# Performance work log

Hardware: AMD Instinct MI355X
Metric: run time of the kernel (lower is better)

## Reference

```python
"""Hybrid streaming-encoder trunk: 2 layers of parallel head groups (Hymba-style).

Each layer applies pre-RMSNorm, then ONE combined input projection whose columns
are split between two token-mixer head groups:
  A) multi-scale retention (RetNet), chunkwise-recurrent form, chunk-causal
  B) differential attention (Diff-Transformer) with ALiBi and a block-causal chunk mask
Each group has a SiLU gate path of its own width (Mamba-block style widening).
The gated group outputs are concatenated and sent through ONE output projection,
then added to the residual. 16 learned meta tokens are prepended, and a final
RMSNorm is applied. The meta tokens are dropped from the output.

Inputs:  x (BATCH, SEQ, D_MODEL) float32 plus per-layer parameters stacked on a
         leading DEPTH axis.
Output:  (BATCH, SEQ, D_MODEL)
"""
import jax, jax.numpy as jnp
from jax import lax
import numpy as np

D_MODEL = 2048
BATCH = 4
SEQ = 2048
DEPTH = 2

CHUNK = 64
N_META = 16
FRONT_PAD = CHUNK - N_META
Q_BLOCK = 128
EPS = 1e-6

RET_WIDTH = D_MODEL // 2
RET_DV = 128
RET_HEADS = RET_WIDTH // RET_DV
RET_DK = 128
RET_QK = RET_HEADS * RET_DK

DIFF_WIDTH = D_MODEL // 2
DIFF_DH = 64
DIFF_DV = 2 * DIFF_DH
DIFF_HEADS = DIFF_WIDTH // DIFF_DV
DIFF_QK = DIFF_HEADS * 2 * DIFF_DH

MIX_WIDTH = RET_WIDTH + DIFF_WIDTH
IN_SIZES = [RET_QK, RET_QK, RET_WIDTH, RET_WIDTH, DIFF_QK, DIFF_QK, DIFF_WIDTH, DIFF_WIDTH]
IN_WIDTH = sum(IN_SIZES)


def rms_norm(x, g):
    xf = x.astype(jnp.float32)
    y = xf * lax.rsqrt(jnp.mean(xf * xf, axis=-1, keepdims=True) + EPS)
    return (y * g).astype(x.dtype)


def head_layer_norm(o, g):
    B, L, H, E = o.shape
    of = o.astype(jnp.float32)
    mu = jnp.mean(of, axis=-1, keepdims=True)
    var = jnp.mean((of - mu) ** 2, axis=-1, keepdims=True)
    y = ((of - mu) * lax.rsqrt(var + EPS)).reshape(B, L, H * E)
    return (y * g).astype(o.dtype)


def head_rms_norm(o, g):
    B, L, H, E = o.shape
    of = o.astype(jnp.float32)
    y = (of * lax.rsqrt(jnp.mean(of * of, axis=-1, keepdims=True) + EPS)).reshape(B, L, H * E)
    return (y * g).astype(o.dtype)


def retention(q, k, v, valid):
    B, L, H, DK = q.shape
    DV = v.shape[-1]
    N = L // CHUNK
    log_g = jnp.log(1.0 - 2.0 ** (-5.0 - jnp.arange(H, dtype=jnp.float32)))
    k = k * (valid[None, :, None, None].astype(k.dtype) * (DK ** -0.5))
    qc = q.reshape(B, N, CHUNK, H, DK)
    kc = k.reshape(B, N, CHUNK, H, DK)
    vc = v.reshape(B, N, CHUNK, H, DV)
    idx = jnp.arange(CHUNK, dtype=jnp.float32)
    dist = jnp.abs(idx[:, None] - idx[None, :])
    dmat = jnp.exp(log_g[:, None, None] * dist).astype(v.dtype)
    s = jnp.einsum('bnthd,bnshd->bnhts', qc, kc) * dmat
    intra = jnp.einsum('bnhts,bnshe->bnthe', s, vc)
    zeta = jnp.exp(log_g[:, None] * (CHUNK - 1 - idx)[None, :]).astype(v.dtype)
    kv = jnp.einsum('bnshd,hs,bnshe->bnhde', kc, zeta, vc)
    chunk_decay = jnp.exp(log_g * CHUNK).astype(v.dtype)[None, :, None, None]

    def step(state, kv_n):
        return chunk_decay * state + kv_n, state

    init = jnp.zeros((B, H, DK, DV), kv.dtype)
    _, prev = lax.scan(step, init, jnp.moveaxis(kv, 1, 0))
    prev = jnp.moveaxis(prev, 0, 1)
    xi = jnp.exp(log_g[:, None] * (idx + 1.0)[None, :]).astype(v.dtype)
    cross = jnp.einsum('bnthd,bnhde,ht->bnthe', qc, prev, xi)
    return (intra + cross).reshape(B, L, H, DV)


def diff_attention(q, k, v, valid, lam):
    B, L, H, _, DH = q.shape
    nb = L // Q_BLOCK
    slopes = 2.0 ** (-8.0 * jnp.arange(1, H + 1, dtype=jnp.float32) / H)
    kpos = jnp.arange(L)
    kchunk = kpos // CHUNK
    qb_all = jnp.moveaxis(q.reshape(B, nb, Q_BLOCK, H, 2, DH), 1, 0)
    starts = jnp.arange(nb, dtype=jnp.int32) * Q_BLOCK
    scale = DH ** -0.5

    def block(args):
        qb, start = args
        qpos = start + jnp.arange(Q_BLOCK, dtype=jnp.int32)
        dist = jnp.abs(qpos[:, None] - kpos[None, :]).astype(jnp.float32)
        bias = -slopes[:, None, None] * dist
        allowed = (kchunk[None, :] <= (qpos // CHUNK)[:, None]) & valid[None, :]
        s = jnp.einsum('bqhcd,bkhcd->bhcqk', qb, k).astype(jnp.float32) * scale
        s = jnp.where(allowed[None, None, None], s + bias[None, :, None], -jnp.inf)
        p = jax.nn.softmax(s, axis=-1)
        a = p[:, :, 0] - lam * p[:, :, 1]
        return jnp.einsum('bhqk,bkhe->bqhe', a.astype(v.dtype), v)

    o = lax.map(block, (qb_all, starts))
    return jnp.moveaxis(o, 0, 1).reshape(B, L, H, v.shape[-1])


def hybrid_layer(h, valid, g_norm, w_in, w_out, g_ret, g_diff, lq1, lk1, lq2, lk2, lam_init):
    B, L, _ = h.shape
    u = rms_norm(h, g_norm)
    proj = u @ w_in
    offs = np.cumsum(IN_SIZES)[:-1].tolist()
    rq, rk, rv, rgate, dq, dk, dv, dgate = jnp.split(proj, offs, axis=-1)
    r = retention(rq.reshape(B, L, RET_HEADS, RET_DK), rk.reshape(B, L, RET_HEADS, RET_DK),
                  rv.reshape(B, L, RET_HEADS, RET_DV), valid)
    r = head_layer_norm(r, g_ret) * jax.nn.silu(rgate)
    lam = (jnp.exp(jnp.sum(lq1.astype(jnp.float32) * lk1.astype(jnp.float32)))
           - jnp.exp(jnp.sum(lq2.astype(jnp.float32) * lk2.astype(jnp.float32))) + lam_init)
    d = diff_attention(dq.reshape(B, L, DIFF_HEADS, 2, DIFF_DH), dk.reshape(B, L, DIFF_HEADS, 2, DIFF_DH),
                       dv.reshape(B, L, DIFF_HEADS, DIFF_DV), valid, lam)
    d = head_rms_norm(d, g_diff) * (1.0 - lam_init) * jax.nn.silu(dgate)
    y = jnp.concatenate([r, d], axis=-1) @ w_out
    return h + y


def setup_inputs(seed: int = 0) -> dict:
    key = jax.random.key(seed)
    ks = jax.random.split(key, 13)
    f32 = jnp.float32
    return {
        'x': jax.random.normal(ks[0], (BATCH, SEQ, D_MODEL), f32),
        'meta_tokens': jax.random.normal(ks[1], (N_META, D_MODEL), f32),
        'norm_g': 1.0 + 0.01 * jax.random.normal(ks[2], (DEPTH, D_MODEL), f32),
        'w_in': jax.random.normal(ks[3], (DEPTH, D_MODEL, IN_WIDTH), f32) * D_MODEL ** -0.5,
        'w_out': jax.random.normal(ks[4], (DEPTH, MIX_WIDTH, D_MODEL), f32) * MIX_WIDTH ** -0.5,
        'ret_norm_g': 1.0 + 0.01 * jax.random.normal(ks[5], (DEPTH, RET_WIDTH), f32),
        'diff_norm_g': 1.0 + 0.01 * jax.random.normal(ks[6], (DEPTH, DIFF_WIDTH), f32),
        'lambda_q1': 0.1 * jax.random.normal(ks[7], (DEPTH, DIFF_DH), f32),
        'lambda_k1': 0.1 * jax.random.normal(ks[8], (DEPTH, DIFF_DH), f32),
        'lambda_q2': 0.1 * jax.random.normal(ks[9], (DEPTH, DIFF_DH), f32),
        'lambda_k2': 0.1 * jax.random.normal(ks[10], (DEPTH, DIFF_DH), f32),
        'final_norm_g': 1.0 + 0.01 * jax.random.normal(ks[11], (D_MODEL,), f32),
    }


def reference(x, meta_tokens, norm_g, w_in, w_out, ret_norm_g, diff_norm_g,
              lambda_q1, lambda_k1, lambda_q2, lambda_k2, final_norm_g):
    B, S, D = x.shape
    total = CHUNK + S
    Lp = -(-total // Q_BLOCK) * Q_BLOCK
    meta = jnp.broadcast_to(meta_tokens[None].astype(x.dtype), (B, N_META, D))
    h = jnp.concatenate([jnp.zeros((B, FRONT_PAD, D), x.dtype), meta, x,
                         jnp.zeros((B, Lp - total, D), x.dtype)], axis=1)
    pos = jnp.arange(Lp)
    valid = (pos >= FRONT_PAD) & (pos < total)
    for i in range(DEPTH):
        lam_init = 0.8 - 0.6 * float(np.exp(-0.3 * i))
        h = hybrid_layer(h, valid, norm_g[i], w_in[i], w_out[i], ret_norm_g[i], diff_norm_g[i],
                         lambda_q1[i], lambda_k1[i], lambda_q2[i], lambda_k2[i], lam_init)
    h = rms_norm(h, final_norm_g)
    return h[:, CHUNK:CHUNK + S]
```

## Files before the change

### kernel.hip

```cpp
#include <hip/hip_runtime.h>
#include <hip/hip_cooperative_groups.h>
#include <cstdio>
namespace cg = cooperative_groups;

typedef unsigned short bf16_t;
typedef short bf16x8 __attribute__((ext_vector_type(8)));
typedef short s16x4 __attribute__((ext_vector_type(4)));
typedef float f32x4 __attribute__((ext_vector_type(4)));
typedef float f32x2 __attribute__((ext_vector_type(2)));
typedef unsigned u32x4 __attribute__((ext_vector_type(4)));
typedef unsigned u32x2 __attribute__((ext_vector_type(2)));
typedef __bf16 bf16x2_t __attribute__((ext_vector_type(2)));
#define DI __device__ __forceinline__
#define LAS __attribute__((address_space(3)))
#define MFMA16(a, b, c) __builtin_amdgcn_mfma_f32_16x16x32_bf16((a), (b), (c), 0, 0, 0)

constexpr int LROW = 2112;
constexpr int MROWS = 4 * LROW;
constexpr int DM = 2048;
constexpr int NIN = 8192;
constexpr int NCH = 33;
constexpr float LOG2E = 1.4426950408889634f;
constexpr int SMEM_BYTES = 147456 + 64;

struct Params {
  const float *x, *meta, *norm_g, *w_in, *w_out, *ret_g, *diff_g, *lq1, *lk1, *lq2, *lk2, *fin_g;
  float* out;
  bf16_t *WinT, *WoutT, *hb, *proj, *T, *mix, *ST;
  float *h, *ss, *lam, *P2;
  unsigned* ctr;
  unsigned* bar;
};

DI Params load_params() {
  const Params __attribute__((address_space(4)))* q = (const Params __attribute__((address_space(4)))*)__builtin_amdgcn_kernarg_segment_ptr();
  asm volatile("" : "+s"(q));
  Params r; __builtin_memcpy(&r, (const void*)q, sizeof(Params)); return r;
}
DI unsigned pk2(float a, float b) { f32x2 v = {a, b}; bf16x2_t r = __builtin_convertvector(v, bf16x2_t); return __builtin_bit_cast(unsigned, r); }
DI float bf2f(unsigned v16) { return __uint_as_float(v16 << 16); }
DI float bflo(unsigned u) { return __uint_as_float(u << 16); }
DI float bfhi(unsigned u) { return __uint_as_float(u & 0xffff0000u); }
DI int opaque_tid() { int t = threadIdx.x; asm volatile("" : "+v"(t)); return t; }
#define EXP2(x) __builtin_amdgcn_exp2f(x)
DI float xmax16(float x) { const u32x2 r = __builtin_amdgcn_permlane16_swap(__float_as_uint(x), __float_as_uint(x), false, false); return fmaxf(__uint_as_float(r[0]), __uint_as_float(r[1])); }
DI float xmax32(float x) { const u32x2 r = __builtin_amdgcn_permlane32_swap(__float_as_uint(x), __float_as_uint(x), false, false); return fmaxf(__uint_as_float(r[0]), __uint_as_float(r[1])); }
DI float silu(float v) { return v * __builtin_amdgcn_rcpf(1.f + __expf(-v)); }

DI int lds_byte(int r, int c) { int st = (r >> 4) * 2 + (c >> 5), rr = r & 15, cc = c & 31, ob = rr * 64 + cc * 2; return st * 1024 + (ob ^ (((ob >> 9) & 1) << 5)); }
DI int perm32(int rho) { const int n = rho >> 4, i = rho & 15; return 8 * (i >> 2) + 4 * n + (i & 3); }
DI void stage_rc(int b, int& R, int& C) { int st = b / 1024, sb = b % 1024, swz = sb ^ (((sb >> 9) & 1) << 5); R = (st >> 1) * 16 + swz / 64; C = (st & 1) * 32 + (swz % 64) / 2; }

DI void prep_weights(const Params& p, LAS unsigned char* lds, int ubeg, int uend, int wgi, int wgn, bool do_lam) {
  const int tid = opaque_tid();
  const int NTOT = uend;
  const int lrow = tid >> 6, c4 = (tid & 63) * 4;
  f32x4 r[8];
#define PREP_DECODE(u) const float* src; bf16_t* dst; int N; const float* g; int kt, ntile; \
    { const int _l = (u) >= 1280 ? 1 : 0, _v = (u) - _l * 1280; \
      if (_v < 1024) { kt = _v >> 5; ntile = _v & 31; src = p.w_in + (size_t)_l * DM * NIN; dst = p.WinT + (size_t)_l * NIN * DM; N = NIN; g = p.norm_g + _l * DM; } \
      else { const int q = _v - 1024; kt = q >> 3; ntile = q & 7; src = p.w_out + (size_t)_l * DM * DM; dst = p.WoutT + (size_t)_l * DM * DM; N = DM; g = nullptr; } } \
    const int k0 = kt * 64, n0 = ntile * 256;
#define PREP_LOAD(u) do { PREP_DECODE(u) (void)dst; _Pragma("unroll") for (int i = 0; i < 8; ++i) { const int kk = lrow + 8 * i; \
    const f32x4 v = *(const f32x4*)(src + (size_t)(k0 + kk) * N + n0 + c4); const float gg = g ? g[k0 + kk] : 1.f; r[i] = v * gg; } } while (0)
  int u = ubeg + wgi;
  if (u < NTOT) PREP_LOAD(u);
  for (; u < NTOT; u += wgn) {
#pragma unroll
    for (int i = 0; i < 8; ++i) *(LAS f32x4*)(lds + ((lrow + 8 * i) * 260 + c4) * 4) = r[i];
    __syncthreads();
    const int un = u + wgn;
    if (un < NTOT) PREP_LOAD(un);
    {
      PREP_DECODE(u) (void)src; (void)N; (void)g;
      const int n = tid >> 1, kh = (tid & 1) * 32;
      bf16_t* op = dst + (size_t)(n0 + n) * DM + k0 + kh;
#pragma unroll
      for (int q = 0; q < 4; ++q) {
        float f[8];
#pragma unroll
        for (int j = 0; j < 8; ++j) f[j] = *(const LAS float*)(lds + ((kh + q * 8 + j) * 260 + n) * 4);
        const u32x4 o = {pk2(f[0], f[1]), pk2(f[2], f[3]), pk2(f[4], f[5]), pk2(f[6], f[7])};
        *(u32x4*)(op + q * 8) = o;
      }
    }
    __syncthreads();
  }
#undef PREP_DECODE
#undef PREP_LOAD
  if (do_lam && blockIdx.x == 0 && tid < 64) {
    for (int l = 0; l < 2; ++l) {
      float a = p.lq1[l * 64 + tid] * p.lk1[l * 64 + tid], b = p.lq2[l * 64 + tid] * p.lk2[l * 64 + tid];
#pragma unroll
      for (int off = 32; off >= 1; off >>= 1) { a += __shfl_xor(a, off); b += __shfl_xor(b, off); }
      float li = 0.8f - 0.6f * expf(-0.3f * (float)l);
      if (tid == 0) p.lam[l] = expf(a) - expf(b) + li;
    }
  }
}

template <int MODE> DI void rownorm(const Params& p) {
  const int tid = opaque_tid(); const int wave = tid >> 6, lane = tid & 63;
  const int nw = gridDim.x * 8;
  for (int row = (MODE == 1 ? 8192 : 0) + blockIdx.x * 8 + wave; row < MROWS; row += nw) {
    const int b = row / LROW, pos = row - b * LROW;
    if (MODE == 2 && pos < 64) continue;
    const float* src;
    if (MODE <= 1) src = pos < 48 ? nullptr : (pos < 64 ? p.meta + (size_t)(pos - 48) * DM : p.x + ((size_t)b * 2048 + (pos - 64)) * DM);
    else src = p.h + (size_t)row * DM;
    float4 v[8]; float ss = 0.f;
#pragma unroll
    for (int i = 0; i < 8; ++i) {
      v[i] = src ? *(const float4*)(src + i * 256 + lane * 4) : make_float4(0.f, 0.f, 0.f, 0.f);
      if (MODE != 0 && row >= 8192) {
#pragma unroll
        for (int s = 0; s < 8; ++s) { const float4 q = *(const float4*)(p.P2 + ((size_t)s * 256 + (row - 8192)) * DM + i * 256 + lane * 4); v[i].x += q.x; v[i].y += q.y; v[i].z += q.z; v[i].w += q.w; }
      }
      ss += v[i].x * v[i].x + v[i].y * v[i].y + v[i].z * v[i].z + v[i].w * v[i].w;
    }
#pragma unroll
    for (int off = 32; off >= 1; off >>= 1) ss += __shfl_xor(ss, off);
    const float rs = rsqrtf(ss * (1.f / 2048.f) + 1e-6f);
    if (MODE < 2) {
#pragma unroll
      for (int i = 0; i < 8; ++i) {
        if (MODE == 1) *(float4*)(p.h + (size_t)row * DM + i * 256 + lane * 4) = v[i];
        uint2 o; o.x = pk2(v[i].x, v[i].y); o.y = pk2(v[i].z, v[i].w);
        *(uint2*)(p.hb + (size_t)row * DM + i * 256 + lane * 4) = o;
      }
      if (lane == 0) p.ss[(MODE == 0 ? 0 : 1) * MROWS + row] = ss;
    } else {
      float* dst = p.out + ((size_t)b * 2048 + (pos - 64)) * DM;
#pragma unroll
      for (int i = 0; i < 8; ++i) {
        float4 g = *(const float4*)(p.fin_g + i * 256 + lane * 4);
        float4 o; o.x = v[i].x * rs * g.x; o.y = v[i].y * rs * g.y; o.z = v[i].z * rs * g.z; o.w = v[i].w * rs * g.w;
        *(float4*)(dst + i * 256 + lane * 4) = o;
      }
    }
  }
}

constexpr int GK = 2048, GBK = 64, GHALF = 128, GHTB = GHALF * GBK * 2;
constexpr size_t TSTEP = (size_t)256 * GK * 2;
struct Unit { int mt, nt, tr, k0, nkt, nb; };

template <class Epi, class Sched>
DI void gemm_phase(LAS unsigned char* lds, const Sched& S, const Epi& E) {
  const int tid = opaque_tid(), wid = __builtin_amdgcn_readfirstlane(tid >> 6), lane = tid & 63, wr = wid >> 2, wc = wid & 3, fr = lane & 15, fq = lane >> 4;
  constexpr int K = GK;
  unsigned voffA[2], dperm;
#pragma unroll
  for (int i = 0; i < 2; ++i) { int R, C; stage_rc(tid * 16 + i * 8192, R, C); voffA[i] = (unsigned)(R * K + C) * 2u;
    if (i == 0) dperm = (unsigned)((perm32(R & 31) - (R & 31)) * K * 2); }
  const size_t kstep = (size_t)(GBK * 2);
  const size_t hstep = (size_t)GHALF * K * 2;
  const unsigned ldsw = (unsigned)wid * 1024u;
  const int aoff = lds_byte(wr * 64 + fr, fq * 8), boff = lds_byte(wc * 32 + fr, fq * 8);
#define G_SA(b, h) (((b) * 2 + (h)) * GHTB)
#define G_SB(b, h) ((4 + (b) * 2 + (h)) * GHTB)
#define G_STAGE(bufoff, gbase, voff) do { _Pragma("unroll") for (int _i = 0; _i < 2; ++_i) \
    __builtin_amdgcn_global_load_lds((const unsigned*)((const char*)(gbase) + voff[_i]), (LAS unsigned*)(lds + (bufoff) + ldsw + _i * 8192), 16, 0, 0); } while (0)
#define G_LDA(dst, b, h) do { _Pragma("unroll") for (int m = 0; m < 4; ++m) _Pragma("unroll") for (int k = 0; k < 2; ++k) dst[m][k] = *(const LAS bf16x8*)(lds + G_SA(b, h) + aoff + m * 2048 + k * 1024); } while (0)
#define G_LDB(dst, b, h) do { _Pragma("unroll") for (int n = 0; n < 2; ++n) _Pragma("unroll") for (int k = 0; k < 2; ++k) dst[n][k] = *(const LAS bf16x8*)(lds + G_SB(b, h) + boff + n * 2048 + k * 1024); } while (0)
#define G_MMA(ai, bj, At, Bx) do { __builtin_amdgcn_s_setprio(1); _Pragma("unroll") for (int m = 0; m < 4; ++m) _Pragma("unroll") for (int n = 0; n < 2; ++n) _Pragma("unroll") for (int k = 0; k < 2; ++k) \
    acc[ai][bj][m][n] = MFMA16(Bx[n][k], At[m][k], acc[ai][bj][m][n]); __builtin_amdgcn_s_setprio(0); } while (0)
#define G_WAIT_V(n) asm volatile("s_waitcnt vmcnt(" #n ")" ::: "memory")
#define G_WAIT_L(n) asm volatile("s_waitcnt lgkmcnt(" #n ")" ::: "memory")
#define G_BAR __builtin_amdgcn_s_barrier()
#define G_SCHED __builtin_amdgcn_sched_barrier(0)
  Unit cur, nxt; int ui = 0;
  if (!S.next(0, cur)) return;
  f32x4 acc[2][2][4][2];
  E.init(acc, cur, wr, wc, fr, fq);
  bf16x8 At[4][2], B0[2][2], B1[2][2];
  const char* cA = S.pa(cur); const char* cB = S.pb(cur);
  { const unsigned ds0 = cur.nb ? 0u : dperm; const unsigned vb[2] = {voffA[0] + ds0, voffA[1] + ds0};
  G_STAGE(G_SB(0, 0), cB, vb); G_STAGE(G_SA(0, 0), cA, voffA); G_STAGE(G_SB(0, 1), cB + hstep, vb); G_STAGE(G_SA(0, 1), cA + hstep, voffA);
  if (wr == 1) G_BAR;
  G_WAIT_V(4); G_BAR;
  G_STAGE(G_SB(1, 0), cB + kstep, vb); G_STAGE(G_SA(1, 0), cA + kstep, voffA); G_STAGE(G_SB(1, 1), cB + hstep + kstep, vb); }
  G_WAIT_V(6); G_BAR;
  for (;;) {
    const bool has_next = S.next(ui + 1, nxt);
    if (!has_next) nxt = cur;
    const char* nA = has_next ? S.pa(nxt) : cA; const char* nB = has_next ? S.pb(nxt) : cB;
    const int nt = cur.nkt;
    for (int t = 0; t < nt; t += 2) {
      const bool last = (t == nt - 2);
      const char* a1 = cA + (size_t)(t + 1) * kstep;
      const char* a2 = last ? nA : cA + (size_t)(t + 2) * kstep; const char* b2 = last ? nB : cB + (size_t)(t + 2) * kstep;
      const char* a3 = a2 + kstep; const char* b3 = b2 + kstep;
      const bool nbs = last ? (nxt.nb != 0) : (cur.nb != 0);
      const unsigned ds = nbs ? 0u : dperm; const unsigned vb[2] = {voffA[0] + ds, voffA[1] + ds};
      G_LDB(B0, 0, 0); G_SCHED; G_LDA(At, 0, 0); G_STAGE(G_SA(1, 1), a1 + hstep, voffA);
      G_WAIT_L(8); G_BAR; G_WAIT_L(0); G_MMA(0, 0, At, B0); G_BAR; G_SCHED;
      G_LDB(B1, 0, 1); G_STAGE(G_SB(0, 0), b2, vb);
      G_BAR; G_WAIT_L(0); G_MMA(0, 1, At, B1); G_BAR;
      G_LDA(At, 0, 1); G_STAGE(G_SA(0, 0), a2, voffA);
      G_BAR; G_WAIT_L(0); G_MMA(1, 0, At, B0); G_BAR; G_SCHED;
      G_STAGE(G_SB(0, 1), b2 + hstep, vb);
      G_WAIT_V(6); G_BAR; G_MMA(1, 1, At, B1); G_BAR;
      G_LDB(B0, 1, 0); G_SCHED; G_LDA(At, 1, 0); G_STAGE(G_SA(0, 1), a2 + hstep, voffA);
      G_WAIT_L(8); G_BAR; G_WAIT_L(0); G_MMA(0, 0, At, B0); G_BAR; G_SCHED;
      G_LDB(B1, 1, 1); G_STAGE(G_SB(1, 0), b3, vb);
      G_BAR; G_WAIT_L(0); G_MMA(0, 1, At, B1); G_BAR;
      G_LDA(At, 1, 1); G_STAGE(G_SA(1, 0), a3, voffA);
      G_BAR; G_WAIT_L(0); G_MMA(1, 0, At, B0); G_BAR; G_SCHED;
      G_STAGE(G_SB(1, 1), b3 + hstep, vb);
      G_WAIT_V(6); G_BAR; G_MMA(1, 1, At, B1); G_BAR;
    }
    { const int t2 = opaque_tid() & 63; E(acc, cur, wr, wc, t2 & 15, t2 >> 4); }
    if (!has_next) break;
    cur = nxt; cA = nA; cB = nB; ++ui;
    E.init(acc, cur, wr, wc, fr, fq);
  }
  G_WAIT_V(0);
  if (wr == 0) G_BAR;
  G_BAR;
}

#define XB_TMO      128
#define XB_XCNT(j)  (256  + 64 * (j))
#define XB_XSUB(j)  (1280 + 64 * (j))
#define XB_XGEN(j)  (2304 + 64 * (j))
#define XB_TOP      3328
#define XB_TOPGEN   3392
#define XCD_BAR_WORDS 3456
#define XB_SPIN_CAP (1u << 18)
DI unsigned xb_ld(unsigned* p) { return __hip_atomic_load(p, __ATOMIC_RELAXED, __HIP_MEMORY_SCOPE_AGENT); }
DI unsigned xb_add(unsigned* p, unsigned v) { return __hip_atomic_fetch_add(p, v, __ATOMIC_RELAXED, __HIP_MEMORY_SCOPE_AGENT); }
DI unsigned xb_xcc_id() { return (unsigned)__builtin_amdgcn_s_getreg((3 << 11) | 20) & 0xFu; }
#define XB_SPIN(cond, bar) do { unsigned _sp = 0; while (cond) { __builtin_amdgcn_s_sleep(1); \
    if ((++_sp & 255u) == 0u) { if (xb_ld(&(bar)[XB_TMO])) break; if (_sp > XB_SPIN_CAP) { atomicAdd(&(bar)[XB_TMO], 1u); break; } } } } while (0)
struct XcdBarrier { unsigned* bar; unsigned x; volatile LAS unsigned* st; };
DI XcdBarrier xcd_barrier_post(unsigned* bar, volatile LAS unsigned* st) {
  XcdBarrier b; b.bar = bar; b.x = xb_xcc_id(); b.st = st;
  if (threadIdx.x == 0) (void)xb_add(&bar[XB_XCNT(b.x)], 1u);
  return b;
}
DI void xcd_barrier_complete(unsigned* bar, unsigned x, unsigned& nloc, unsigned& nx) {
  const unsigned G = gridDim.x * gridDim.y * gridDim.z;
  unsigned sum, cnt, mine, sp = 0u;
  for (;;) {
    sum = 0u; cnt = 0u; mine = 0u;
#pragma unroll
    for (unsigned j = 0; j < 16; ++j) { const unsigned c = xb_ld(&bar[XB_XCNT(j)]); sum += c; cnt += (c > 0u) ? 1u : 0u; mine = (j == x) ? c : mine; }
    if (sum == G) break;
    __builtin_amdgcn_s_sleep(1);
    if ((++sp & 255u) == 0u) { if (xb_ld(&bar[XB_TMO])) break; if (sp > XB_SPIN_CAP) { atomicAdd(&bar[XB_TMO], 1u); break; } }
  }
  nloc = mine > 0u ? mine : 1u; nx = cnt > 0u ? cnt : 1u;
}
DI void xcd_barrier(const XcdBarrier& b) {
  asm volatile("s_waitcnt vmcnt(0)" ::: "memory");
  __syncthreads();
  if (threadIdx.x == 0) {
    unsigned* bar = b.bar;
    __builtin_amdgcn_s_waitcnt(0);
    unsigned nloc = b.st[0], nx = b.st[1];
    if (nloc == 0u) { xcd_barrier_complete(bar, b.x, nloc, nx); b.st[0] = nloc; b.st[1] = nx; }
    const unsigned old = xb_add(&bar[XB_XSUB(b.x)], 1u);
    const unsigned gen = old / nloc;
    if (old + 1u == (gen + 1u) * nloc) {
      __builtin_amdgcn_fence(__ATOMIC_RELEASE, "agent");
      asm volatile("s_waitcnt vmcnt(0)" ::: "memory");
      const unsigned og = xb_add(&bar[XB_TOP], 1u);
      const unsigned tg = og / nx;
      if (og + 1u == (tg + 1u) * nx) xb_add(&bar[XB_TOPGEN], 1u);
      else XB_SPIN(xb_ld(&bar[XB_TOPGEN]) == tg, bar);
      __builtin_amdgcn_fence(__ATOMIC_ACQUIRE, "agent");
      xb_add(&bar[XB_XGEN(b.x)], 1u);
      asm volatile("s_waitcnt vmcnt(0)" ::: "memory");
    } else {
      XB_SPIN(xb_ld(&bar[XB_XGEN(b.x)]) == gen, bar);
      __builtin_amdgcn_fence(__ATOMIC_ACQUIRE, "agent");
      asm volatile("s_waitcnt vmcnt(0)" ::: "memory");
    }
  }
  __syncthreads();
}

DI void tile_map(int wgid, int nM, int nN, int& pm, int& pn) {
  const int nwg = nM * nN;
  { int q = nwg / 8, r = nwg % 8, xcd = wgid % 8, off = wgid / 8; wgid = (xcd < r ? xcd * (q + 1) : r * (q + 1) + (xcd - r) * q) + off; }
  const int nig = 8 * nN, gid = wgid / nig, fm = gid * 8, gsz = min(nM - fm, 8);
  pm = fm + ((wgid % nig) % gsz); pn = (wgid % nig) / gsz;
}

struct Sched1 {
  const bf16_t* hb; const bf16_t* W; int ubeg, uend;
  DI bool next(int i, Unit& u) const {
    const int U = ubeg + i * (int)gridDim.x + (int)blockIdx.x; if (U >= uend) return false;
    int pm, pn;
    if (U < 928) tile_map(U, 29, 32, pm, pn);
    else if (U < 1024) { const int q = U - 928, c = q % 24; pm = 29 + q / 24; pn = c < 12 ? c : c + 4; }
    else { const int q = U - 1024, g = q & 7; pm = 29 + (q >> 3); pn = g < 4 ? 12 + g : 24 + g; }
    u.mt = pm; u.nt = pn; u.k0 = 0; u.nkt = 32; const int g = pn >> 2; u.tr = (g == 1 || g == 2 || g == 6) ? 1 : 0; u.nb = u.tr; return true;
  }
  DI const char* pa(const Unit& u) const { return u.tr ? (const char*)W + (size_t)u.nt * TSTEP : (const char*)hb + (size_t)u.mt * TSTEP; }
  DI const char* pb(const Unit& u) const { return u.tr ? (const char*)hb + (size_t)u.mt * TSTEP : (const char*)W + (size_t)u.nt * TSTEP; }
};
struct Sched2 {
  const bf16_t* mix; const bf16_t* W;
  DI bool next(int i, Unit& u) const {
    const int U = i * (int)gridDim.x + (int)blockIdx.x; if (U >= 256 + 64) return false;
    if (U < 256) { int pm, pn; tile_map(U, 32, 8, pm, pn); u.mt = pm; u.nt = pn; u.tr = 0; u.k0 = 0; u.nkt = 32; u.nb = 0; }
    else { const int j = U - 256; u.mt = 32; u.nt = j >> 3; u.tr = 1 + (j & 7); u.k0 = (j & 7) * 256; u.nkt = 4; u.nb = 0; }
    return true;
  }
  DI const char* pa(const Unit& u) const { return (const char*)mix + (size_t)u.mt * TSTEP + (size_t)u.k0 * 2; }
  DI const char* pb(const Unit& u) const { return (const char*)W + (size_t)u.nt * TSTEP + (size_t)u.k0 * 2; }
};

DI void acc_zero(f32x4 (&acc)[2][2][4][2]) {
#pragma unroll
  for (int a = 0; a < 2; ++a)
#pragma unroll
    for (int b = 0; b < 2; ++b)
#pragma unroll
      for (int m = 0; m < 4; ++m)
#pragma unroll
        for (int n = 0; n < 2; ++n) acc[a][b][m][n] = (f32x4){0.f, 0.f, 0.f, 0.f};
}
struct Epi1 {
  bf16_t* proj; bf16_t* T; const float* ss;
  DI void init(f32x4 (&acc)[2][2][4][2], const Unit&, int, int, int, int) const { acc_zero(acc); }
  DI void operator()(const f32x4 (&acc)[2][2][4][2], const Unit& u, int wr, int wc, int fr, int fq) const {
    const int g = u.nt >> 2;
    if (!u.tr) {
      const float sc = (g == 4) ? 0.125f * LOG2E : 1.f;
      const int n0 = u.nt * 256 + wc * 32 + fq * 8;
#pragma unroll
      for (int ai = 0; ai < 2; ++ai)
#pragma unroll
        for (int mi = 0; mi < 4; ++mi) {
          const int m = u.mt * 256 + ai * 128 + wr * 64 + mi * 16 + fr;
          const float rs = rsqrtf(ss[m] * (1.f / 2048.f) + 1e-6f) * sc;
          bf16_t* rowp = proj + (size_t)m * NIN + n0;
#pragma unroll
          for (int bj = 0; bj < 2; ++bj) {
            const f32x4 a = acc[ai][bj][mi][0], c = acc[ai][bj][mi][1];
            const u32x4 o = {pk2(a[0] * rs, a[1] * rs), pk2(a[2] * rs, a[3] * rs), pk2(c[0] * rs, c[1] * rs), pk2(c[2] * rs, c[3] * rs)};
            *(u32x4*)(rowp + bj * 128) = o;
          }
        }
    } else {
      const int tbase = (g == 1 ? 0 : (g == 2 ? 1024 : 2048)) - g * 1024;
#pragma unroll
      for (int bj = 0; bj < 2; ++bj) {
        const int mb = u.mt * 256 + bj * 128 + wc * 32;
        const int b = mb / LROW, posb = mb - b * LROW;
        const f32x4 q0 = *(const f32x4*)(ss + mb + 4 * fq), q1 = *(const f32x4*)(ss + mb + 16 + 4 * fq);
        float rs[8];
#pragma unroll
        for (int j = 0; j < 4; ++j) { rs[j] = rsqrtf(q0[j] * (1.f / 2048.f) + 1e-6f); rs[4 + j] = rsqrtf(q1[j] * (1.f / 2048.f) + 1e-6f); }
        const int p0 = posb + 4 * fq, p1 = p0 + 16;
        if (g == 1) {
#pragma unroll
          for (int j = 0; j < 4; ++j) { rs[j] = (p0 + j >= 48) ? rs[j] * 0.08838834764831845f : 0.f; rs[4 + j] = (p1 + j >= 48) ? rs[4 + j] * 0.08838834764831845f : 0.f; }
        }
#pragma unroll
        for (int ai = 0; ai < 2; ++ai)
#pragma unroll
          for (int mi = 0; mi < 4; ++mi) {
            const int col = u.nt * 256 + ai * 128 + wr * 64 + mi * 16 + fr;
            const f32x4 a = acc[ai][bj][mi][0], c = acc[ai][bj][mi][1];
            float v[8] = {a[0] * rs[0], a[1] * rs[1], a[2] * rs[2], a[3] * rs[3], c[0] * rs[4], c[1] * rs[5], c[2] * rs[6], c[3] * rs[7]};
            if (g == 1) {
              const int hh = (col - 1024) >> 7;
              const float l2g = log2f(1.f - exp2f(-5.f - (float)hh));
              const int z0 = 63 - (p0 & 63), z1 = 63 - (p1 & 63);
#pragma unroll
              for (int j = 0; j < 4; ++j) { v[j] *= exp2f(l2g * (float)(z0 - j)); v[4 + j] *= exp2f(l2g * (float)(z1 - j)); }
            }
            const u32x4 o = {pk2(v[0], v[1]), pk2(v[2], v[3]), pk2(v[4], v[5]), pk2(v[6], v[7])};
            const int trow = (g == 1) ? (col & ~31) + 16 * ((col >> 2) & 1) + 4 * ((col >> 3) & 3) + (col & 3) : col;
            *(u32x4*)(T + ((size_t)(b * 3072 + tbase + trow)) * LROW + posb + 8 * fq) = o;
          }
      }
    }
  }
};
struct Epi2 {
  float* h; float* P2; bf16_t* hb; float* ssn; const float* x; const float* meta;
  DI void init(f32x4 (&acc)[2][2][4][2], const Unit& u, int wr, int wc, int fr, int fq) const {
    if (u.tr) { acc_zero(acc); return; }
    const int n0 = u.nt * 256 + wc * 32 + fq * 8;
#pragma unroll
    for (int ai = 0; ai < 2; ++ai)
#pragma unroll
      for (int mi = 0; mi < 4; ++mi) {
        const int m = u.mt * 256 + ai * 128 + wr * 64 + mi * 16 + fr;
        const float* rowp = h + (size_t)m * DM + n0;
        if (x) { const int b = m / LROW, pos = m - b * LROW; rowp = pos < 48 ? nullptr : (pos < 64 ? meta + (size_t)(pos - 48) * DM : x + ((size_t)b * 2048 + (pos - 64)) * DM) + n0; }
#pragma unroll
        for (int bj = 0; bj < 2; ++bj)
#pragma unroll
          for (int ni = 0; ni < 2; ++ni) acc[ai][bj][mi][ni] = rowp ? *(const f32x4*)(rowp + bj * 128 + ni * 4) : (f32x4){0.f, 0.f, 0.f, 0.f};
      }
  }
  DI void operator()(const f32x4 (&acc)[2][2][4][2], const Unit& u, int wr, int wc, int fr, int fq) const {
    const int n0 = u.nt * 256 + wc * 32 + fq * 8;
#pragma unroll
    for (int ai = 0; ai < 2; ++ai)
#pragma unroll
      for (int mi = 0; mi < 4; ++mi) {
        const int m = u.mt * 256 + ai * 128 + wr * 64 + mi * 16 + fr;
        float* rowp = (u.tr ? P2 + ((size_t)(u.tr - 1) * 256 + (m - 8192)) * DM : h + (size_t)m * DM) + n0;
        float sq = 0.f;
#pragma unroll
        for (int bj = 0; bj < 2; ++bj) {
          const f32x4 a = acc[ai][bj][mi][0], c = acc[ai][bj][mi][1];
          *(f32x4*)(rowp + bj * 128) = a; *(f32x4*)(rowp + bj * 128 + 4) = c;
          if (ssn && !u.tr) {
            sq += a[0] * a[0] + a[1] * a[1] + a[2] * a[2] + a[3] * a[3] + c[0] * c[0] + c[1] * c[1] + c[2] * c[2] + c[3] * c[3];
            const u32x4 o = {pk2(a[0], a[1]), pk2(a[2], a[3]), pk2(c[0], c[1]), pk2(c[2], c[3])};
            *(u32x4*)(hb + (size_t)m * DM + n0 + bj * 128) = o;
          }
        }
        if (ssn && !u.tr) {
          sq += __shfl_xor(sq, 16); sq += __shfl_xor(sq, 32);
          if (fq == 0) unsafeAtomicAdd(ssn + m, sq);
        }
      }
  }
};

DI void gemm1_phase(const Params& p, int l, LAS unsigned char* lds, int ubeg, int uend) {
  Sched1 S{p.hb, p.WinT + (size_t)l * NIN * DM, ubeg, uend}; Epi1 E{p.proj, p.T, p.ss + (size_t)l * MROWS};
  gemm_phase(lds, S, E);
}
DI void gemm2_phase(const Params& p, int l, LAS unsigned char* lds) {
  Sched2 S{p.mix, p.WoutT + (size_t)l * DM * DM}; Epi2 E{p.h, p.P2, p.hb, l == 0 ? p.ss + MROWS : nullptr, l == 0 ? p.x : nullptr, p.meta};
  gemm_phase(lds, S, E);
}

DI void ret_scan_chain(const Params& p, int b, int h, LAS unsigned char* lds, unsigned* done_ctr) {
  constexpr int D = 6;
  const int tid = opaque_tid(), w = __builtin_amdgcn_readfirstlane(tid >> 6), lane = tid & 63, fr = lane & 15, fq = lane >> 4;
  const float l2g = log2f(1.f - exp2f(-5.f - (float)h));
  const float dec64 = exp2f(l2g * 64.f);
  const int sub16 = lds_byte(fr, fq * 8);
  const int fillT = lds_byte(tid >> 3, (tid & 7) * 8);
  const bf16_t* gk = p.T + (size_t)b * 3072 * LROW + (size_t)(h * 128 + (tid >> 3)) * LROW + (tid & 7) * 8;
  u32x4* so = (u32x4*)p.ST + ((size_t)((b * 8 + h) * NCH) * 8 + w) * 256 + lane;
  f32x4 st[8];
#pragma unroll
  for (int i = 0; i < 8; ++i) st[i] = (f32x4){0.f, 0.f, 0.f, 0.f};
  u32x4 ring[D][4];
#define SCAN_LOAD(slot, n) do { const bf16_t* _t = gk + (n) * 64; ring[slot][0] = *(const u32x4*)_t; ring[slot][1] = *(const u32x4*)(_t + (size_t)64 * LROW); \
    ring[slot][2] = *(const u32x4*)(_t + (size_t)1024 * LROW); ring[slot][3] = *(const u32x4*)(_t + (size_t)1088 * LROW); } while (0)
#define SCAN_STORE(n) do { _Pragma("unroll") for (int kd = 0; kd < 4; ++kd) { const f32x4 sa = st[2 * kd], sc = st[2 * kd + 1]; \
    const u32x4 bsu = {pk2(sa[0], sa[1]), pk2(sa[2], sa[3]), pk2(sc[0], sc[1]), pk2(sc[2], sc[3])}; so[(size_t)(n) * 2048 + kd * 64] = bsu; } } while (0)
#pragma unroll
  for (int i = 0; i < D; ++i) SCAN_LOAD(i, i);
#pragma unroll
  for (int n = 0; n < NCH - 1; ++n) {
    const int slot = n % D, bo = (n & 1) * 32768;
    *(LAS u32x4*)(lds + bo + fillT) = ring[slot][0]; *(LAS u32x4*)(lds + bo + fillT + 8192) = ring[slot][1];
    *(LAS u32x4*)(lds + bo + 16384 + fillT) = ring[slot][2]; *(LAS u32x4*)(lds + bo + 16384 + fillT + 8192) = ring[slot][3];
    if (n + D < NCH - 1) SCAN_LOAD(slot, n + D);
    __syncthreads();
    SCAN_STORE(n);
    const bf16x8 vf0 = *(const LAS bf16x8*)(lds + bo + 16384 + w * 2048 + sub16), vf1 = *(const LAS bf16x8*)(lds + bo + 16384 + w * 2048 + 1024 + sub16);
#pragma unroll
    for (int db = 0; db < 8; ++db) {
      st[db] *= dec64;
      const bf16x8 a0 = *(const LAS bf16x8*)(lds + bo + sub16 + db * 2048);
      const bf16x8 a1 = *(const LAS bf16x8*)(lds + bo + sub16 + db * 2048 + 1024);
      st[db] = MFMA16(a0, vf0, st[db]); st[db] = MFMA16(a1, vf1, st[db]);
    }
  }
  SCAN_STORE(NCH - 1);
  asm volatile("s_waitcnt vmcnt(0)" ::: "memory");
  __syncthreads();
  if (threadIdx.x == 0) { __builtin_amdgcn_fence(__ATOMIC_RELEASE, "agent"); asm volatile("s_waitcnt vmcnt(0)" ::: "memory"); xb_add(done_ctr, 1u); }
#undef SCAN_LOAD
#undef SCAN_STORE
}

DI void retention_items(const Params& p, int l, LAS unsigned char* lds, int first, int stride, int count) {
  constexpr int QS = 0, KS = 16384, VTS = 49152, PS = 65536, OS = 73728;
  const int tid = opaque_tid(), w = __builtin_amdgcn_readfirstlane(tid >> 6), lane = tid & 63, fr = lane & 15, fq = lane >> 4;
  const int sub16 = lds_byte(fr, fq * 8), sub8a = lds_byte(fr, fq * 4), sub8b = lds_byte(fr, fq * 4 + 16);
  const int dq = (tid & 15) * 8;
  const int fillQ = (dq >> 6) * 8192 + lds_byte(tid >> 4, dq & 63);
  const int fillT = lds_byte(tid >> 3, (tid & 7) * 8);
  const int sb = w & 3, tb0 = (w >> 2) * 2;
  const int kbase = KS + sb * 2048 + sub16, qbase = QS + tb0 * 2048 + sub16;
  const int pbase = PS + tb0 * 2048 + (sb >> 1) * 1024 + lds_byte(fr, fq * 8 + 4 * (sb & 1));
  const int vbase = VTS + w * 2048 + sub16;
  const int obase = OS + ((fq * 4) * 132 + w * 16 + fr) * 4;
  const int nbase = OS + ((tid >> 3) * 132 + (tid & 7) * 16) * 4;
  u32x4 pq0, pq1, pk0, pk1, pv0, pv1, ns0, ns1, ns2, ns3, ng0, ng1;
#define RET_GLOAD(it) do { const int _bh = (it) / NCH, _n = (it) - _bh * NCH, _b = _bh >> 3, _h = _bh & 7; \
    const bf16_t* _q = p.proj + ((size_t)_b * LROW + _n * 64 + (tid >> 4)) * NIN + _h * 128 + dq; \
    const bf16_t* _t = p.T + ((size_t)_b * 3072 + 1024 + _h * 128 + (tid >> 3)) * LROW + _n * 64 + (tid & 7) * 8; \
    pq0 = *(const u32x4*)_q; pq1 = *(const u32x4*)(_q + (size_t)32 * NIN); pk0 = *(const u32x4*)(_t - (size_t)1024 * LROW); pk1 = *(const u32x4*)(_t - (size_t)960 * LROW); \
    pv0 = *(const u32x4*)_t; pv1 = *(const u32x4*)(_t + (size_t)64 * LROW); \
    const u32x4* _sp = (const u32x4*)p.ST + ((size_t)(it) * 8 + w) * 256 + lane; ns0 = _sp[0]; ns1 = _sp[64]; ns2 = _sp[128]; ns3 = _sp[192]; \
    const bf16_t* _gp = p.proj + ((size_t)_b * LROW + _n * 64 + (tid >> 3)) * NIN + 3072 + _h * 128 + (tid & 7) * 16; \
    ng0 = *(const u32x4*)_gp; ng1 = *(const u32x4*)(_gp + 8); } while (0)
  int it = first;
  const int iend = first + stride * count;
  if (it < iend) RET_GLOAD(it);
  for (; it < iend; it += stride) {
    const int bh = it / NCH, n = it - bh * NCH, b = bh >> 3, h = bh & 7;
    const float l2g = log2f(1.f - exp2f(-5.f - (float)h));
    *(LAS u32x4*)(lds + QS + fillQ) = pq0; *(LAS u32x4*)(lds + QS + fillQ + 4096) = pq1;
    {
      const int d0 = tid >> 3, s0 = (tid & 7) * 8;
#pragma unroll
      for (int i = 0; i < 2; ++i) {
        const u32x4 kv = i ? pk1 : pk0;
        const int r_ = d0 + 64 * i, d = (r_ & ~31) + 8 * ((r_ >> 2) & 3) + 4 * ((r_ >> 4) & 1) + (r_ & 3), ko = KS + (d >> 6) * 8192;
#pragma unroll
        for (int j = 0; j < 8; ++j) {
          const unsigned wv = kv[j >> 1];
          const int st = (s0 & 32) + 16 * (j >> 2) + 4 * ((s0 >> 3) & 3) + (j & 3);
          *(LAS bf16_t*)(lds + ko + lds_byte(st, d & 63)) = (bf16_t)((j & 1) ? (wv >> 16) : (wv & 0xffffu));
        }
      }
    }
    *(LAS u32x4*)(lds + VTS + fillT) = pv0; *(LAS u32x4*)(lds + VTS + fillT + 8192) = pv1;
    const u32x4 sf0 = ns0, sf1 = ns1, sf2 = ns2, sf3 = ns3, g0 = ng0, g1 = ng1;
    __syncthreads();
    if (it + stride < iend) RET_GLOAD(it + stride);
    const size_t row = (size_t)b * LROW + n * 64 + (tid >> 3);
    {
      f32x4 s0 = {0.f, 0.f, 0.f, 0.f}, s1 = {0.f, 0.f, 0.f, 0.f};
#pragma unroll
      for (int ks = 0; ks < 4; ++ks) {
        const int off = (ks >> 1) * 8192 + (ks & 1) * 1024;
        const bf16x8 a = *(const LAS bf16x8*)(lds + kbase + off);
        const bf16x8 b0 = *(const LAS bf16x8*)(lds + qbase + off);
        const bf16x8 b1 = *(const LAS bf16x8*)(lds + qbase + off + 2048);
        s0 = MFMA16(a, b0, s0); s1 = MFMA16(a, b1, s1);
      }
      const int srow = sb * 16 + fq * 4;
#pragma unroll
      for (int i = 0; i < 2; ++i) {
        const f32x4 sv = i ? s1 : s0;
        const int t = (tb0 + i) * 16 + fr;
        const float v0 = sv[0] * EXP2(l2g * (fabsf((float)(t - srow)) - (float)(63 - srow))), v1 = sv[1] * EXP2(l2g * (fabsf((float)(t - srow - 1)) - (float)(62 - srow)));
        const float v2 = sv[2] * EXP2(l2g * (fabsf((float)(t - srow - 2)) - (float)(61 - srow))), v3 = sv[3] * EXP2(l2g * (fabsf((float)(t - srow - 3)) - (float)(60 - srow)));
        const u32x2 o = {pk2(v0, v1), pk2(v2, v3)};
        *(LAS u32x2*)(lds + pbase + i * 2048) = o;
      }
    }
    __syncthreads();
    {
      const bf16x8 vf0 = *(const LAS bf16x8*)(lds + vbase), vf1 = *(const LAS bf16x8*)(lds + vbase + 1024);
      f32x4 o[4], cr[4];
#pragma unroll
      for (int tb = 0; tb < 4; ++tb) {
        o[tb] = (f32x4){0.f, 0.f, 0.f, 0.f}; cr[tb] = (f32x4){0.f, 0.f, 0.f, 0.f};
        const bf16x8 a0 = *(const LAS bf16x8*)(lds + PS + sub16 + tb * 2048);
        const bf16x8 a1 = *(const LAS bf16x8*)(lds + PS + sub16 + tb * 2048 + 1024);
        o[tb] = MFMA16(a0, vf0, o[tb]); o[tb] = MFMA16(a1, vf1, o[tb]);
      }
#pragma unroll
      for (int kd = 0; kd < 4; ++kd) {
        const bf16x8 bsv = __builtin_bit_cast(bf16x8, kd == 0 ? sf0 : (kd == 1 ? sf1 : (kd == 2 ? sf2 : sf3)));
#pragma unroll
        for (int tb = 0; tb < 4; ++tb) {
          const bf16x8 a = *(const LAS bf16x8*)(lds + QS + (kd >> 1) * 8192 + (tb * 2 + (kd & 1)) * 1024 + sub16);
          cr[tb] = MFMA16(a, bsv, cr[tb]);
        }
      }
#pragma unroll
      for (int tb = 0; tb < 4; ++tb)
#pragma unroll
        for (int j = 0; j < 4; ++j) o[tb][j] += EXP2(l2g * (float)(tb * 16 + fq * 4 + j + 1)) * cr[tb][j];
#pragma unroll
      for (int tb = 0; tb < 4; ++tb)
#pragma unroll
        for (int j = 0; j < 4; ++j) *(LAS float*)(lds + obase + (tb * 16 + j) * 528) = o[tb][j];
    }
    __syncthreads();
    {
      const int seg = tid & 7;
      const f32x4 x0 = *(const LAS f32x4*)(lds + nbase), x1 = *(const LAS f32x4*)(lds + nbase + 16), x2 = *(const LAS f32x4*)(lds + nbase + 32), x3 = *(const LAS f32x4*)(lds + nbase + 48);
      f32x4 xs = x0 + x1 + x2 + x3;
      float sum = xs[0] + xs[1] + xs[2] + xs[3];
      sum += __shfl_xor(sum, 1); sum += __shfl_xor(sum, 2); sum += __shfl_xor(sum, 4);
      const float mu = sum * (1.f / 128.f);
      const f32x4 d0 = x0 - mu, d1 = x1 - mu, d2 = x2 - mu, d3 = x3 - mu;
      const f32x4 q = d0 * d0 + d1 * d1 + d2 * d2 + d3 * d3;
      float vs = q[0] + q[1] + q[2] + q[3];
      vs += __shfl_xor(vs, 1); vs += __shfl_xor(vs, 2); vs += __shfl_xor(vs, 4);
      const float rn = rsqrtf(vs * (1.f / 128.f) + 1e-6f);
      const float* gr = p.ret_g + l * 1024 + h * 128 + seg * 16;
      const f32x4 w0 = *(const f32x4*)gr, w1 = *(const f32x4*)(gr + 4), w2 = *(const f32x4*)(gr + 8), w3 = *(const f32x4*)(gr + 12);
      uint4 oa, ob;
      oa.x = pk2(d0[0] * rn * w0[0] * silu(bflo(g0[0])), d0[1] * rn * w0[1] * silu(bfhi(g0[0])));
      oa.y = pk2(d0[2] * rn * w0[2] * silu(bflo(g0[1])), d0[3] * rn * w0[3] * silu(bfhi(g0[1])));
      oa.z = pk2(d1[0] * rn * w1[0] * silu(bflo(g0[2])), d1[1] * rn * w1[1] * silu(bfhi(g0[2])));
      oa.w = pk2(d1[2] * rn * w1[2] * silu(bflo(g0[3])), d1[3] * rn * w1[3] * silu(bfhi(g0[3])));
      ob.x = pk2(d2[0] * rn * w2[0] * silu(bflo(g1[0])), d2[1] * rn * w2[1] * silu(bfhi(g1[0])));
      ob.y = pk2(d2[2] * rn * w2[2] * silu(bflo(g1[1])), d2[3] * rn * w2[3] * silu(bfhi(g1[1])));
      ob.z = pk2(d3[0] * rn * w3[0] * silu(bflo(g1[2])), d3[1] * rn * w3[1] * silu(bfhi(g1[2])));
      ob.w = pk2(d3[2] * rn * w3[2] * silu(bflo(g1[3])), d3[3] * rn * w3[3] * silu(bfhi(g1[3])));
      bf16_t* mp = p.mix + row * DM + h * 128 + seg * 16;
      *(uint4*)mp = oa; *(uint4*)(mp + 8) = ob;
    }
  }
#undef RET_GLOAD
}

DI void diff_pv(LAS unsigned char* lds, int vgb, const bf16x8 (&pfr)[2][2], f32x4 (&o)[2][8], int sub16) {
  __builtin_amdgcn_s_setprio(1);
#pragma unroll
  for (int eb = 0; eb < 8; ++eb)
#pragma unroll
    for (int kp = 0; kp < 2; ++kp) {
      const bf16x8 a = *(const LAS bf16x8*)(lds + vgb + (eb * 2 + kp) * 1024 + sub16);
      o[0][eb] = MFMA16(a, pfr[0][kp], o[0][eb]);
      o[1][eb] = MFMA16(a, pfr[1][kp], o[1][eb]);
    }
  __builtin_amdgcn_s_setprio(0);
}
DI void diff_tile(bool general, LAS unsigned char* lds, int kfb, const bf16x8 (&qf)[2][2], f32x4 (&o)[2][8], bf16x8 (&pfr)[2][2], float& m0, float& m1, float& l0, float& l1,
                  const f32x4 (&cj)[4], float slope2, int kt, int qrow, int fq) {
  f32x4 s[2][4];
#pragma unroll
  for (int kb = 0; kb < 4; ++kb) {
    const f32x4 init = cj[kb];
    const bf16x8 a0 = *(const LAS bf16x8*)(lds + kfb + (kb * 2) * 1024);
    const bf16x8 a1 = *(const LAS bf16x8*)(lds + kfb + (kb * 2 + 1) * 1024);
    s[0][kb] = MFMA16(a0, qf[0][0], init); s[1][kb] = MFMA16(a0, qf[1][0], init);
    s[0][kb] = MFMA16(a1, qf[0][1], s[0][kb]); s[1][kb] = MFMA16(a1, qf[1][1], s[1][kb]);
  }
  const float tconst = slope2 * (float)(kt * 64);
#pragma unroll
  for (int rb = 0; rb < 2; ++rb) {
    if (general) {
      const int qrel = qrow + rb * 16 - kt * 64;
      const float ms2 = -2.f * slope2;
#pragma unroll
      for (int kb = 0; kb < 4; ++kb)
#pragma unroll
        for (int j = 0; j < 4; ++j) {
          const int kl = kb * 16 + fq * 4 + j;
          float v = s[rb][kb][j] + ms2 * (float)max(kl - qrel, 0);
          if (kt == 0 && kl < 48) v = -INFINITY;
          s[rb][kb][j] = v;
        }
    }
    float mx = fmaxf(fmaxf(s[rb][0][0], s[rb][0][1]), fmaxf(s[rb][0][2], s[rb][0][3]));
#pragma unroll
    for (int kb = 1; kb < 4; ++kb) mx = fmaxf(fmaxf(mx, fmaxf(s[rb][kb][0], s[rb][kb][1])), fmaxf(s[rb][kb][2], s[rb][kb][3]));
    mx = xmax32(xmax16(mx));
// ... 224 lines not shown
```

Before: 1.137 ms.

## Prefetch row sum-of-squares into LDS and remap retention fill thread layouts

The first GEMM epilogue now pulls the per-row sum-of-squares values into a double-buffered LDS slot with an asynchronous global-to-LDS load issued at tile init. This keeps those scattered global reads off the epilogue's critical path. Separately, the thread-to-row/column mapping used to fill Q, V and the scan's T tiles into LDS is permuted, likely to reduce LDS bank conflicts or improve global coalescing. This adds LDS usage above the 128 KiB offset and relies on the load completing before the epilogue reads it, without an explicit wait.

```diff
diff --git a/kernel.hip b/kernel.hip
--- a/kernel.hip
+++ b/kernel.hip
@@ -172,7 +172,7 @@
   Unit cur, nxt; int ui = 0;
   if (!S.next(0, cur)) return;
   f32x4 acc[2][2][4][2];
-  E.init(acc, cur, wr, wc, fr, fq);
+  E.init(acc, cur, wr, wc, fr, fq, lds, 0);
   bf16x8 At[4][2], B0[2][2], B1[2][2];
   const char* cA = S.pa(cur); const char* cB = S.pb(cur);
   { const unsigned ds0 = cur.nb ? 0u : dperm; const unsigned vb[2] = {voffA[0] + ds0, voffA[1] + ds0};
@@ -210,10 +210,10 @@
       G_STAGE(G_SB(1, 1), b3 + hstep, vb);
       G_WAIT_V(6); G_BAR; G_MMA(1, 1, At, B1); G_BAR;
     }
-    { const int t2 = opaque_tid() & 63; E(acc, cur, wr, wc, t2 & 15, t2 >> 4); }
+    { const int t2 = opaque_tid() & 63; E(acc, cur, wr, wc, t2 & 15, t2 >> 4, lds, ui & 1); }
     if (!has_next) break;
     cur = nxt; cA = nA; cB = nB; ++ui;
-    E.init(acc, cur, wr, wc, fr, fq);
+    { const int t3 = opaque_tid() & 63; E.init(acc, cur, wr, wc, t3 & 15, t3 >> 4, lds, ui & 1); }
   }
   G_WAIT_V(0);
   if (wr == 0) G_BAR;
@@ -325,8 +325,13 @@
 }
 struct Epi1 {
   bf16_t* proj; bf16_t* T; const float* ss;
-  DI void init(f32x4 (&acc)[2][2][4][2], const Unit&, int, int, int, int) const { acc_zero(acc); }
-  DI void operator()(const f32x4 (&acc)[2][2][4][2], const Unit& u, int wr, int wc, int fr, int fq) const {
+  DI void init(f32x4 (&acc)[2][2][4][2], const Unit& u, int wr, int wc, int fr, int fq, LAS unsigned char* lds, int par) const {
+    acc_zero(acc);
+    if (wr == 0)
+      __builtin_amdgcn_global_load_lds((const unsigned*)(ss + u.mt * 256 + wc * 64 + fq * 16 + fr), (LAS unsigned*)(lds + 131072 + par * 1024 + wc * 256), 4, 0, 0);
+  }
+  DI void operator()(const f32x4 (&acc)[2][2][4][2], const Unit& u, int wr, int wc, int fr, int fq, LAS unsigned char* lds, int par) const {
+    const LAS float* ssl = (const LAS float*)(lds + 131072 + par * 1024);
     const int g = u.nt >> 2;
     if (!u.tr) {
       const float sc = (g == 4) ? 0.125f * LOG2E : 1.f;
@@ -336,7 +341,7 @@
 #pragma unroll
         for (int mi = 0; mi < 4; ++mi) {
           const int m = u.mt * 256 + ai * 128 + wr * 64 + mi * 16 + fr;
-          const float rs = rsqrtf(ss[m] * (1.f / 2048.f) + 1e-6f) * sc;
+          const float rs = rsqrtf(ssl[ai * 128 + wr * 64 + mi * 16 + fr] * (1.f / 2048.f) + 1e-6f) * sc;
           bf16_t* rowp = proj + (size_t)m * NIN + n0;
 #pragma unroll
           for (int bj = 0; bj < 2; ++bj) {
@@ -351,7 +356,7 @@
       for (int bj = 0; bj < 2; ++bj) {
         const int mb = u.mt * 256 + bj * 128 + wc * 32;
         const int b = mb / LROW, posb = mb - b * LROW;
-        const f32x4 q0 = *(const f32x4*)(ss + mb + 4 * fq), q1 = *(const f32x4*)(ss + mb + 16 + 4 * fq);
+        const f32x4 q0 = *(const LAS f32x4*)(ssl + bj * 128 + wc * 32 + 4 * fq), q1 = *(const LAS f32x4*)(ssl + bj * 128 + wc * 32 + 16 + 4 * fq);
         float rs[8];
 #pragma unroll
         for (int j = 0; j < 4; ++j) { rs[j] = rsqrtf(q0[j] * (1.f / 2048.f) + 1e-6f); rs[4 + j] = rsqrtf(q1[j] * (1.f / 2048.f) + 1e-6f); }
@@ -384,7 +389,7 @@
 };
 struct Epi2 {
   float* h; float* P2; bf16_t* hb; float* ssn; const float* x; const float* meta;
-  DI void init(f32x4 (&acc)[2][2][4][2], const Unit& u, int wr, int wc, int fr, int fq) const {
+  DI void init(f32x4 (&acc)[2][2][4][2], const Unit& u, int wr, int wc, int fr, int fq, LAS unsigned char*, int) const {
     if (u.tr) { acc_zero(acc); return; }
     const int n0 = u.nt * 256 + wc * 32 + fq * 8;
 #pragma unroll
@@ -400,7 +405,7 @@
           for (int ni = 0; ni < 2; ++ni) acc[ai][bj][mi][ni] = rowp ? *(const f32x4*)(rowp + bj * 128 + ni * 4) : (f32x4){0.f, 0.f, 0.f, 0.f};
       }
   }
-  DI void operator()(const f32x4 (&acc)[2][2][4][2], const Unit& u, int wr, int wc, int fr, int fq) const {
+  DI void operator()(const f32x4 (&acc)[2][2][4][2], const Unit& u, int wr, int wc, int fr, int fq, LAS unsigned char*, int) const {
     const int n0 = u.nt * 256 + wc * 32 + fq * 8;
 #pragma unroll
     for (int ai = 0; ai < 2; ++ai)
@@ -442,8 +447,9 @@
   const float l2g = log2f(1.f - exp2f(-5.f - (float)h));
   const float dec64 = exp2f(l2g * 64.f);
   const int sub16 = lds_byte(fr, fq * 8);
-  const int fillT = lds_byte(tid >> 3, (tid & 7) * 8);
-  const bf16_t* gk = p.T + (size_t)b * 3072 * LROW + (size_t)(h * 128 + (tid >> 3)) * LROW + (tid & 7) * 8;
+  const int frow = ((tid >> 4) & 31) * 2 + ((tid >> 2) & 1), fcol = ((tid >> 3) & 1) * 32 + (tid & 3) * 8;
+  const int fillT = lds_byte(frow, fcol);
+  const bf16_t* gk = p.T + (size_t)b * 3072 * LROW + (size_t)(h * 128 + frow) * LROW + fcol;
   u32x4* so = (u32x4*)p.ST + ((size_t)((b * 8 + h) * NCH) * 8 + w) * 256 + lane;
   f32x4 st[8];
 #pragma unroll
@@ -484,9 +490,10 @@
   constexpr int QS = 0, KS = 16384, VTS = 49152, PS = 65536, OS = 73728;
   const int tid = opaque_tid(), w = __builtin_amdgcn_readfirstlane(tid >> 6), lane = tid & 63, fr = lane & 15, fq = lane >> 4;
   const int sub16 = lds_byte(fr, fq * 8), sub8a = lds_byte(fr, fq * 4), sub8b = lds_byte(fr, fq * 4 + 16);
-  const int dq = (tid & 15) * 8;
-  const int fillQ = (dq >> 6) * 8192 + lds_byte(tid >> 4, dq & 63);
-  const int fillT = lds_byte(tid >> 3, (tid & 7) * 8);
+  const int tq = ((tid >> 5) & 15) * 2 + ((tid >> 2) & 1), dq = ((tid >> 4) & 1) * 64 + ((tid >> 3) & 1) * 32 + (tid & 3) * 8;
+  const int ve = ((tid >> 4) & 31) * 2 + ((tid >> 2) & 1), vs0 = ((tid >> 3) & 1) * 32 + (tid & 3) * 8;
+  const int fillQ = (dq >> 6) * 8192 + lds_byte(tq, dq & 63);
+  const int fillT = lds_byte(ve, vs0);
   const int sb = w & 3, tb0 = (w >> 2) * 2;
   const int kbase = KS + sb * 2048 + sub16, qbase = QS + tb0 * 2048 + sub16;
   const int pbase = PS + tb0 * 2048 + (sb >> 1) * 1024 + lds_byte(fr, fq * 8 + 4 * (sb & 1));
@@ -495,10 +502,11 @@
   const int nbase = OS + ((tid >> 3) * 132 + (tid & 7) * 16) * 4;
   u32x4 pq0, pq1, pk0, pk1, pv0, pv1, ns0, ns1, ns2, ns3, ng0, ng1;
 #define RET_GLOAD(it) do { const int _bh = (it) / NCH, _n = (it) - _bh * NCH, _b = _bh >> 3, _h = _bh & 7; \
-    const bf16_t* _q = p.proj + ((size_t)_b * LROW + _n * 64 + (tid >> 4)) * NIN + _h * 128 + dq; \
-    const bf16_t* _t = p.T + ((size_t)_b * 3072 + 1024 + _h * 128 + (tid >> 3)) * LROW + _n * 64 + (tid & 7) * 8; \
-    pq0 = *(const u32x4*)_q; pq1 = *(const u32x4*)(_q + (size_t)32 * NIN); pk0 = *(const u32x4*)(_t - (size_t)1024 * LROW); pk1 = *(const u32x4*)(_t - (size_t)960 * LROW); \
-    pv0 = *(const u32x4*)_t; pv1 = *(const u32x4*)(_t + (size_t)64 * LROW); \
+    const bf16_t* _q = p.proj + ((size_t)_b * LROW + _n * 64 + tq) * NIN + _h * 128 + dq; \
+    const bf16_t* _tk = p.T + ((size_t)_b * 3072 + _h * 128 + (tid >> 3)) * LROW + _n * 64 + (tid & 7) * 8; \
+    const bf16_t* _tv = p.T + ((size_t)_b * 3072 + 1024 + _h * 128 + ve) * LROW + _n * 64 + vs0; \
+    pq0 = *(const u32x4*)_q; pq1 = *(const u32x4*)(_q + (size_t)32 * NIN); pk0 = *(const u32x4*)_tk; pk1 = *(const u32x4*)(_tk + (size_t)64 * LROW); \
+    pv0 = *(const u32x4*)_tv; pv1 = *(const u32x4*)(_tv + (size_t)64 * LROW); \
     const u32x4* _sp = (const u32x4*)p.ST + ((size_t)(it) * 8 + w) * 256 + lane; ns0 = _sp[0]; ns1 = _sp[64]; ns2 = _sp[128]; ns3 = _sp[192]; \
     const bf16_t* _gp = p.proj + ((size_t)_b * LROW + _n * 64 + (tid >> 3)) * NIN + 3072 + _h * 128 + (tid & 7) * 16; \
     ng0 = *(const u32x4*)_gp; ng1 = *(const u32x4*)(_gp + 8); } while (0)
```

Measured after the change: 1.133 ms. About the same (-0.3%).
